# Performance work log

Measured on AMD Instinct MI355X. Metric: run time of the kernel, lower is better.

## Reference

```python
import math
import jax, jax.numpy as jnp
from jax import lax
import numpy as np

D_MODEL = 1024
BATCH = 16
SEQ = 2048
DEPTH = 4

PLE_DIM = 256
D_FF = 2816
RMS_EPS = 1e-6
N_BRANCH = 3
MIX_W = 512

HG_HEADS = 8
HG_DK = 64
HG_DV = 64
HG_CHUNK = 64
NSA_HEADS = 8
NSA_KV_HEADS = 2
NSA_HD = 64
CMP_LEN = 32
CMP_STRIDE = 16
CMP_HIDDEN = 128
SLC_BLOCK = 64
SLC_TOPN = 8
SLC_QBLOCK = 64
WIN = 256
WIN_QBLOCK = 128
RW_HEADS = 8
RW_HD = 64
RW_DECAY_LORA = 64
RW_A_LORA = 64
RW_GATE_LORA = 128
RW_GN_EPS = 64e-5
REL_BUCKETS = 32
REL_MAX_DIST = 128

HG_W = HG_HEADS * HG_DK
NSA_W = NSA_HEADS * NSA_HD
NSA_KV_W = NSA_KV_HEADS * NSA_HD
RW_W = RW_HEADS * RW_HD
RW_SIZES = (RW_W, RW_W, RW_W, RW_DECAY_LORA, RW_A_LORA, RW_GATE_LORA)
RW_COLS = 3 * RW_W + RW_DECAY_LORA + RW_A_LORA + RW_GATE_LORA
IN_SIZES = (HG_W, HG_W, HG_W, HG_W, NSA_W, NSA_KV_W, NSA_KV_W, NSA_KV_W, NSA_KV_W, NSA_KV_W, NSA_KV_W, 3 * NSA_HEADS, RW_COLS, N_BRANCH * D_MODEL)
IN_COLS = 4 * HG_W + NSA_W + 6 * NSA_KV_W + 3 * NSA_HEADS + RW_COLS + N_BRANCH * D_MODEL


def _split(t, sizes):
    return jnp.split(t, np.cumsum(sizes)[:-1].tolist(), axis=-1)


def rmsnorm(x, g, eps=RMS_EPS):
    xf = x.astype(jnp.float32)
    y = xf * lax.rsqrt(jnp.mean(xf * xf, axis=-1, keepdims=True) + eps)
    return (y * g.astype(jnp.float32)).astype(x.dtype)


def swiglu(x, w_gu, w_d):
    gate, up = jnp.split(x @ w_gu, 2, axis=-1)
    return (jax.nn.silu(gate) * up) @ w_d


def t5_bucket(n):
    n = jnp.maximum(n, 0)
    max_exact = REL_BUCKETS // 2
    nf = jnp.maximum(n, 1).astype(jnp.float32)
    large = max_exact + (jnp.log(nf / max_exact) / math.log(REL_MAX_DIST / max_exact) * (REL_BUCKETS - max_exact)).astype(jnp.int32)
    large = jnp.minimum(large, REL_BUCKETS - 1)
    return jnp.where(n < max_exact, n, large)


def masked_softmax(logits, mask):
    logits = jnp.where(mask, logits.astype(jnp.float32), -jnp.inf)
    m = jnp.max(logits, axis=-1, keepdims=True)
    m = jnp.where(jnp.isfinite(m), m, 0.0)
    e = jnp.exp(logits - m)
    return e / jnp.maximum(jnp.sum(e, axis=-1, keepdims=True), 1e-30)


def hgrn2(q_raw, f_raw, i_raw, g_raw, lb, norm_g):
    B, S, _ = q_raw.shape
    H, C = HG_HEADS, HG_CHUNK
    N = S // C
    f32 = jnp.float32
    z = f_raw.astype(f32)
    lb = jnp.maximum(lb, 0.0)
    log_f = jnp.logaddexp(jax.nn.log_sigmoid(z), jnp.log(lb) + jax.nn.log_sigmoid(-z))
    k = (1.0 - lb) * jax.nn.sigmoid(-z)
    q = jax.nn.silu(q_raw.astype(f32))
    v = i_raw.astype(f32)

    def chunks(t, d):
        return t.reshape(B, N, C, H, d).transpose(1, 0, 3, 2, 4)

    causal = jnp.tril(jnp.ones((C, C), dtype=bool))[:, :, None]

    def step(state, inp):
        qc, kc, vc, lfc = inp
        b = jnp.cumsum(lfc, axis=2)
        decay = jnp.exp(jnp.where(causal, b[:, :, :, None, :] - b[:, :, None, :, :], -jnp.inf))
        scores = jnp.sum(qc[:, :, :, None, :] * kc[:, :, None, :, :] * decay, axis=-1)
        o = scores @ vc + jnp.einsum("bhtd,bhde->bhte", qc * jnp.exp(b), state)
        b_end = b[:, :, -1:, :]
        state = jnp.exp(b_end[:, :, 0, :, None]) * state + jnp.einsum("bhsd,bhse->bhde", kc * jnp.exp(b_end - b), vc)
        return state, o

    state0 = jnp.zeros((B, H, HG_DK, HG_DV), f32)
    _, o = lax.scan(step, state0, (chunks(q, HG_DK), chunks(k, HG_DK), chunks(v, HG_DV), chunks(log_f, HG_DK)))
    o = o.transpose(1, 0, 3, 2, 4).reshape(B, S, H, HG_DV)
    o = o * lax.rsqrt(jnp.mean(o * o, axis=-1, keepdims=True) + RMS_EPS) * norm_g.astype(f32).reshape(H, HG_DV)
    o = o.reshape(B, S, H * HG_DV) * jax.nn.silu(g_raw.astype(f32))
    return o.astype(q_raw.dtype)


def nsa(q_raw, k_cmp, v_cmp, k_slc, v_slc, k_win, v_win, gate_raw, pe, w1, w2, rel_bias):
    B, S, _ = q_raw.shape
    G, HPG, Dh = NSA_KV_HEADS, NSA_HEADS // NSA_KV_HEADS, NSA_HD
    q = q_raw.reshape(B, S, G, HPG, Dh) * (Dh ** -0.5)
    kv = lambda t: t.reshape(B, S, G, Dh)
    pos = jnp.arange(S)

    n_cmp = (S - CMP_LEN) // CMP_STRIDE + 1
    blk_idx = np.arange(n_cmp)[:, None] * CMP_STRIDE + np.arange(CMP_LEN)[None, :]

    def compress(t, pe_, w1_, w2_):
        blocks = t[:, blk_idx] + pe_[None, None, :, None, :]
        hid = jax.nn.silu(jnp.einsum("bnlgd,ldh->bngh", blocks, w1_.reshape(CMP_LEN, Dh, CMP_HIDDEN)))
        return hid @ w2_

    kc = compress(kv(k_cmp), pe[0], w1[0], w2[0])
    vc = compress(kv(v_cmp), pe[1], w1[1], w2[1])
    dist_c = pos[:, None] - jnp.asarray(blk_idx[:, -1])[None, :]
    bias_c = rel_bias[t5_bucket(dist_c)].reshape(S, n_cmp, G, HPG).transpose(2, 3, 0, 1)
    p_cmp = masked_softmax(jnp.einsum("bsghd,bngd->bghsn", q, kc) + bias_c, dist_c >= 0)
    o_cmp = jnp.einsum("bghsn,bngd->bsghd", p_cmp, vc.astype(jnp.float32))

    n_slc = S // SLC_BLOCK
    s_lo = np.arange(n_slc) * SLC_BLOCK
    cover = ((blk_idx[:, :1] <= (s_lo + SLC_BLOCK - 1)[None, :]) & (blk_idx[:, -1:] >= s_lo[None, :])).astype(np.float32)
    imp = jnp.einsum("bghsn,nm->bgsm", p_cmp, jnp.asarray(cover))
    cur = (pos // SLC_BLOCK)[:, None]
    blk = jnp.arange(n_slc)[None, :]
    forced = (blk == 0) | (blk == cur) | (blk == cur - 1)
    score = jnp.where(forced, jnp.inf, jnp.where(blk <= cur, imp, -jnp.inf))
    n_sel = min(SLC_TOPN, n_slc)
    _, sel = lax.top_k(score, n_sel)

    ks = kv(k_slc).reshape(B, n_slc, SLC_BLOCK, G, Dh).transpose(0, 3, 1, 2, 4)
    vs = kv(v_slc).reshape(B, n_slc, SLC_BLOCK, G, Dh).transpose(0, 3, 1, 2, 4)
    n_qb = S // SLC_QBLOCK
    q_b = q.reshape(B, n_qb, SLC_QBLOCK, G, HPG, Dh).transpose(1, 0, 2, 3, 4, 5)
    sel_b = sel.reshape(B, G, n_qb, SLC_QBLOCK, n_sel).transpose(2, 0, 1, 3, 4)
    qpos_b = pos.reshape(n_qb, SLC_QBLOCK)
    bi = jnp.arange(B)[:, None, None, None]
    gi = jnp.arange(G)[None, :, None, None]
    table_g = rel_bias.reshape(REL_BUCKETS, G, HPG).transpose(1, 0, 2)
    n_keys = n_sel * SLC_BLOCK

    def slc_block(args):
        qb, sb, qp = args
        kg = ks[bi, gi, sb].reshape(B, G, SLC_QBLOCK, n_keys, Dh)
        vg = vs[bi, gi, sb].reshape(B, G, SLC_QBLOCK, n_keys, Dh)
        kpos = (sb[..., None] * SLC_BLOCK + jnp.arange(SLC_BLOCK)).reshape(B, G, SLC_QBLOCK, n_keys)
        dist = qp[None, None, :, None] - kpos
        bias = table_g[gi, t5_bucket(dist)].transpose(0, 1, 4, 2, 3)
        logits = jnp.einsum("bqghd,bgqkd->bghqk", qb, kg) + bias
        pr = masked_softmax(logits, (dist >= 0)[:, :, None])
        return jnp.einsum("bghqk,bgqkd->bqghd", pr, vg.astype(jnp.float32))

    o_slc = lax.map(slc_block, (q_b, sel_b, qpos_b)).transpose(1, 0, 2, 3, 4, 5).reshape(B, S, G, HPG, Dh)

    nwb = S // WIN_QBLOCK
    nprev = WIN // WIN_QBLOCK
    kw_len = (nprev + 1) * WIN_QBLOCK

    def band(t):
        tb = jnp.pad(t.reshape(B, nwb, WIN_QBLOCK, G, Dh), ((0, 0), (nprev, 0), (0, 0), (0, 0), (0, 0)))
        return jnp.concatenate([tb[:, j:j + nwb] for j in range(nprev + 1)], axis=2)

    kwb, vwb = band(kv(k_win)), band(kv(v_win))
    ka = np.arange(kw_len)
    rel = nprev * WIN_QBLOCK + np.arange(WIN_QBLOCK)[:, None] - ka[None, :]
    kpos_w = (np.arange(nwb)[:, None] - nprev) * WIN_QBLOCK + ka[None, :]
    mask_w = ((rel >= 0) & (rel < WIN))[None] & (kpos_w >= 0)[:, None, :]
    bias_w = rel_bias[t5_bucket(jnp.asarray(rel))].reshape(WIN_QBLOCK, kw_len, G, HPG).transpose(2, 3, 0, 1)
    qw = q.reshape(B, nwb, WIN_QBLOCK, G, HPG, Dh)
    pw = masked_softmax(jnp.einsum("bnqghd,bnkgd->bnghqk", qw, kwb) + bias_w, jnp.asarray(mask_w)[None, :, None, None])
    o_win = jnp.einsum("bnghqk,bnkgd->bnqghd", pw, vwb.astype(jnp.float32)).reshape(B, S, G, HPG, Dh)

    g = jax.nn.sigmoid(gate_raw.astype(jnp.float32)).reshape(B, S, G, HPG, 3)
    o = g[..., 0:1] * o_cmp + g[..., 1:2] * o_slc + g[..., 2:3] * o_win
    return o.reshape(B, S, NSA_W).astype(q_raw.dtype)


def rwkv7(proj, mu, w0, wB, a0, aB, gB, k_k, k_a, r_k, ln_w, ln_b):
    B, S, _ = proj.shape
    H, N = RW_HEADS, RW_HD
    f32 = jnp.float32
    prev = jnp.pad(proj, ((0, 0), (1, 0), (0, 0)))[:, :-1]
    xm = proj + (prev - proj) * mu
    r, k, v, wl, al, gl = _split(xm, RW_SIZES)
    w = -jax.nn.softplus(-(w0 + jnp.tanh(wl) @ wB)) - 0.5
    decay = jnp.exp(-jnp.exp(w.astype(f32)))
    a = jax.nn.sigmoid(a0 + al @ aB)
    g = jax.nn.sigmoid(gl) @ gB
    hd = lambda t: t.astype(f32).reshape(B, S, H, N)
    kk = hd(k * k_k)
    kk = kk / jnp.maximum(jnp.sqrt(jnp.sum(kk * kk, axis=-1, keepdims=True)), 1e-12)
    k = k * (1.0 + (a - 1.0) * k_a)
    r_h, k_h, v_h, a_h, w_h = hd(r), hd(k), hd(v), hd(a), hd(decay)
    tm = lambda t: t.transpose(1, 0, 2, 3)

    def step(st, inp):
        r_t, w_t, k_t, v_t, kk_t, a_t = inp
        sa = jnp.einsum("bhvk,bhk->bhv", st, -kk_t)
        st = st * w_t[:, :, None, :] + sa[..., None] * (kk_t * a_t)[:, :, None, :] + v_t[..., None] * k_t[:, :, None, :]
        return st, jnp.einsum("bhvk,bhk->bhv", st, r_t)

    st0 = jnp.zeros((B, H, N, N), f32)
    _, y = lax.scan(step, st0, (tm(r_h), tm(w_h), tm(k_h), tm(v_h), tm(kk), tm(a_h)))
    y = y.transpose(1, 0, 2, 3)
    mean = jnp.mean(y, axis=-1, keepdims=True)
    var = jnp.mean(jnp.square(y - mean), axis=-1, keepdims=True)
    y = (y - mean) * lax.rsqrt(var + RW_GN_EPS) * ln_w.astype(f32).reshape(H, N) + ln_b.astype(f32).reshape(H, N)
    y = y + jnp.sum(r_h * k_h * r_k.astype(f32), axis=-1, keepdims=True) * v_h
    return (y.reshape(B, S, H * N) * g.astype(f32)).astype(proj.dtype)


def setup_inputs(seed: int = 0) -> dict:
    key = jax.random.key(seed)
    keys = iter(jax.random.split(key, 40))
    f32 = jnp.float32
    L, D = DEPTH, D_MODEL

    def nrm(shape, scale):
        return jax.random.normal(next(keys), shape, f32) * scale

# ... rest of the reference not shown
```

## Files before the change

kernel.hip:

```cpp
#include <hip/hip_runtime.h>
#include <hip/hip_cooperative_groups.h>
#include <cstdio>
namespace cg = cooperative_groups;

#define LAS __attribute__((address_space(3)))
#define DI __device__ __forceinline__
typedef unsigned short bf16_t;
typedef short bf16x8 __attribute__((ext_vector_type(8)));
typedef float f32x4 __attribute__((ext_vector_type(4)));
typedef float f32x2 __attribute__((ext_vector_type(2)));
typedef float f32x16 __attribute__((ext_vector_type(16)));
typedef unsigned u32x4 __attribute__((ext_vector_type(4)));
typedef unsigned u32x2 __attribute__((ext_vector_type(2)));

constexpr int T_TOK = 32768, SEQ = 2048, NB = 16, DM = 1024, DFF = 2816, DEPTH = 4;
constexpr int PLD = 8448;
constexpr int C_HQ = 0, C_HF = 512, C_HI = 1024, C_HG = 1536, C_NQ = 2048, C_KC = 2560, C_VC = 2688, C_KS = 2816, C_VS = 2944,
              C_KW = 3072, C_VW = 3200, C_NG = 3328, C_RW = 3352, C_MG = 5376, IN_REAL = 5144, IN_COLS = 8216;
enum { I_X = 0, I_P, I_F1N, I_F1GU, I_F1D, I_MIXN, I_WIN, I_HGLB, I_HGN, I_PE, I_CW1, I_CW2, I_RELB, I_MU, I_W0, I_WB, I_A0, I_AB, I_GB,
       I_KK, I_KA, I_RK, I_LNW, I_LNB, I_WBR, I_WOUT, I_F2N, I_F2GU, I_F2D, I_PLEN, I_PLEG, I_PLEW, I_FINN, N_INPUTS };

constexpr size_t WS_BAR = 0;
constexpr size_t WS_PEB = 16384;
constexpr size_t WS_WBF = 20480;
constexpr size_t E_GU1 = 0, E_D1 = E_GU1 + 5632ull * 1024, E_IN = E_D1 + 1024ull * 2816, E_BR = E_IN + 8448ull * 1024, E_OUT = E_BR + 3ull * 1024 * 512,
                 E_GU2 = E_GU1, E_D2 = E_D1  , E_PG = E_OUT + 1024ull * 1024, E_PW = E_PG + 1024ull * 1024,
                 E_C1 = E_PW + 1024ull * 256, E_LORA = E_C1 + 2ull * 256 * 1024, E_END = E_LORA + 1536ull * 256;
constexpr size_t WS_UN = WS_WBF + E_END * 2;
constexpr size_t WS_ORW = WS_UN + (size_t)T_TOK * 1024 * 2;
constexpr size_t WS_XK = WS_ORW + (size_t)T_TOK * 512 * 2;
constexpr size_t WS_XV = WS_XK + 4096ull * 1024 * 2;
constexpr size_t WS_P01 = WS_XV + 4096ull * 1024 * 2;
constexpr size_t WS_KC = WS_P01 + 2ull * 4096 * 256 * 4;
constexpr size_t WS_LACT = WS_KC + 2ull * 16 * 2 * 128 * 64 * 4;
constexpr size_t WS_PROJ = WS_LACT + (size_t)T_TOK * 256 * 2;
constexpr size_t WS_END = WS_PROJ + (size_t)T_TOK * PLD * 2;
constexpr size_t WS_ACT = WS_PROJ;
constexpr size_t WS_PB = WS_PROJ + 200ull * 1024 * 1024;
constexpr size_t WS_TMP = WS_PROJ + 256ull * 1024 * 1024;
constexpr int LDS_BYTES = 144 * 1024;

struct Params {
    const float* in[N_INPUTS];
    float* out;
    unsigned char* ws;
    int ph_lo, ph_hi;
};
typedef const Params __attribute__((address_space(4)))* CP;

DI int tid_() { int t = threadIdx.x; asm volatile("" : "+v"(t)); return t; }
DI int bid_() { int b = blockIdx.x; asm volatile("" : "+s"(b)); return b; }
typedef __bf16 bf16v2 __attribute__((ext_vector_type(2)));
DI float bf2f(bf16_t b) { return __uint_as_float(((unsigned)b) << 16); }
DI unsigned pack2(float lo, float hi) { const f32x2 v = {lo, hi}; return __builtin_bit_cast(unsigned, __builtin_convertvector(v, bf16v2)); }
DI bf16_t f2bf(float f) { return (bf16_t)(pack2(f, 0.f) & 0xFFFFu); }
DI float sigmoidf_(float x) { return __builtin_amdgcn_rcpf(1.0f + __builtin_amdgcn_exp2f(-1.4426950408889634f * x)); }
DI float siluf_(float x) { return x * __builtin_amdgcn_rcpf(1.0f + __builtin_amdgcn_exp2f(-1.4426950408889634f * x)); }
DI float shfl_xor_(float v, int mask, int lane) { return __int_as_float(__builtin_amdgcn_ds_bpermute((lane ^ mask) << 2, __float_as_int(v))); }
DI float dppf_(float v, int) { return v; }
#define DPPF(v, ctrl) __int_as_float(__builtin_amdgcn_mov_dpp(__float_as_int(v), ctrl, 0xF, 0xF, true))
DI float wave_sum(float v) {
    v += DPPF(v, 0xB1); v += DPPF(v, 0x4E); v += DPPF(v, 0x141); v += DPPF(v, 0x140);
    const float s0 = __int_as_float(__builtin_amdgcn_readlane(__float_as_int(v), 0)), s1 = __int_as_float(__builtin_amdgcn_readlane(__float_as_int(v), 16));
    const float s2 = __int_as_float(__builtin_amdgcn_readlane(__float_as_int(v), 32)), s3 = __int_as_float(__builtin_amdgcn_readlane(__float_as_int(v), 48));
    return (s0 + s1) + (s2 + s3);
}

namespace pg8 {
constexpr int BM = 256, BK = 64, HALF = 128, HTB = HALF * BK * 2, STAGE_BYTES = 8 * HTB, NXCD = 8, WGM = 8;
DI int lds_byte(int r, int c) { const int st = (r >> 4) * 2 + (c >> 5), rr = r & 15, cc = c & 31, ob = rr * 64 + cc * 2; return st * 1024 + (ob ^ (((ob >> 9) & 1) << 5)); }
DI void stage_rc(int b, int& R, int& C) { const int st = b / 1024, sb = b % 1024, swz = sb ^ (((sb >> 9) & 1) << 5); R = (st >> 1) * 16 + swz / 64; C = (st & 1) * 32 + (swz % 64) / 2; }
DI int perm32(int rho) { const int n = rho >> 4, i = rho & 15; return 8 * (i >> 2) + 4 * n + (i & 3); }
struct Unit { int pm, pn; };
struct Gemm { const bf16_t* A; const bf16_t* Bt; int M, N, K, lda; };
struct StaticOrder {
    int nM, nN, nwg, G, c;
    DI void init(int M, int N, int G_, int c_) { nM = M / BM; nN = N / BM; nwg = nM * nN; G = G_; c = c_; }
    DI bool next(int i, Unit& u) const {
        const long L = (long)i * G + c; if (L >= nwg) return false;
        int wgid = (int)L; { const int q = nwg / NXCD, r = nwg % NXCD, xcd = wgid % NXCD, off = wgid / NXCD; wgid = (xcd < r ? xcd * (q + 1) : r * (q + 1) + (xcd - r) * q) + off; }
        const int nig = WGM * nN, gid = wgid / nig, fm = gid * WGM, gsz = (nM - fm) < WGM ? (nM - fm) : WGM;
        u.pm = fm + ((wgid % nig) % gsz); u.pn = (wgid % nig) / gsz; return true;
    }
};

template <class Epi>
DI void gemm_phase(LAS unsigned char* lds, const Gemm g, const StaticOrder& S, const Epi& E) {
    int tid = tid_();
    const int wid = __builtin_amdgcn_readfirstlane(tid >> 6), lane = tid & 63, wr = wid >> 2, wc = wid & 3, fr = lane & 15, fq = lane >> 4;
    const int K = g.K, nt = K / BK, lda = g.lda;
    unsigned voffA[2], voffB[2];
#pragma unroll
    for (int i = 0; i < 2; ++i) { int R, C; stage_rc(tid * 16 + i * 8192, R, C); const int Rb = Epi::PERM ? ((R & ~31) + perm32(R & 31)) : R;
        voffA[i] = (unsigned)(R * lda + C) * 2u; voffB[i] = (unsigned)(Rb * K + C) * 2u; }
    const size_t kstep = (size_t)(BK * 2);
    const size_t hstepA = (size_t)HALF * lda * 2, hstepB = (size_t)HALF * K * 2;
    const size_t tstepA = 2 * hstepA, tstepB = 2 * hstepB;
    const unsigned ldsw = (unsigned)wid * 1024u;
    const int aoff = lds_byte(wr * 64 + fr, fq * 8), boff = lds_byte(wc * 32 + fr, fq * 8);
#define PG8_SA(b, h) (((b) * 2 + (h)) * HTB)
#define PG8_SB(b, h) ((4 + (b) * 2 + (h)) * HTB)
#define PG8_STAGE(bufoff, gbase, voff) do { _Pragma("unroll") for (int _i = 0; _i < 2; ++_i) \
        __builtin_amdgcn_global_load_lds((const unsigned*)((const char*)(gbase) + (voff)[_i]), (LAS unsigned*)(lds + (bufoff) + ldsw + _i * 8192), 16, 0, 0); } while (0)
#define PG8_LDA(dst, b, h) do { _Pragma("unroll") for (int m = 0; m < 4; ++m) _Pragma("unroll") for (int k = 0; k < 2; ++k) dst[m][k] = *(const LAS bf16x8*)(lds + PG8_SA(b, h) + aoff + m * 2048 + k * 1024); } while (0)
#define PG8_LDB(dst, b, h) do { _Pragma("unroll") for (int n = 0; n < 2; ++n) _Pragma("unroll") for (int k = 0; k < 2; ++k) dst[n][k] = *(const LAS bf16x8*)(lds + PG8_SB(b, h) + boff + n * 2048 + k * 1024); } while (0)
#define PG8_MMA(ai, bj, At, Bt) do { __builtin_amdgcn_s_setprio(1); _Pragma("unroll") for (int m = 0; m < 4; ++m) _Pragma("unroll") for (int n = 0; n < 2; ++n) _Pragma("unroll") for (int k = 0; k < 2; ++k) \
        acc[ai][bj][m][n] = __builtin_amdgcn_mfma_f32_16x16x32_bf16(Bt[n][k], At[m][k], acc[ai][bj][m][n], 0, 0, 0); __builtin_amdgcn_s_setprio(0); } while (0)
#define PG8_WAIT_V(n) asm volatile("s_waitcnt vmcnt(" #n ")" ::: "memory")
#define PG8_WAIT_L(n) asm volatile("s_waitcnt lgkmcnt(" #n ")" ::: "memory")
#define PG8_BAR __builtin_amdgcn_s_barrier()
#define PG8_SCHED __builtin_amdgcn_sched_barrier(0)
    Unit cur, nxt; int ui = 0;
    if (!S.next(0, cur)) return;
    f32x4 acc[2][2][4][2];
#pragma unroll
    for (int a = 0; a < 2; ++a)
#pragma unroll
        for (int b = 0; b < 2; ++b)
#pragma unroll
            for (int m = 0; m < 4; ++m)
#pragma unroll
                for (int n = 0; n < 2; ++n) acc[a][b][m][n] = (f32x4){0.f, 0.f, 0.f, 0.f};
    bf16x8 At[4][2], B0[2][2], B1[2][2];
    const char* cA = (const char*)g.A + (size_t)cur.pm * tstepA; const char* cB = (const char*)g.Bt + (size_t)cur.pn * tstepB;
    PG8_STAGE(PG8_SB(0, 0), cB, voffB); PG8_STAGE(PG8_SA(0, 0), cA, voffA); PG8_STAGE(PG8_SB(0, 1), cB + hstepB, voffB); PG8_STAGE(PG8_SA(0, 1), cA + hstepA, voffA);
    if (wr == 1) PG8_BAR;
    PG8_WAIT_V(4); PG8_BAR;
    PG8_STAGE(PG8_SB(1, 0), cB + kstep, voffB); PG8_STAGE(PG8_SA(1, 0), cA + kstep, voffA); PG8_STAGE(PG8_SB(1, 1), cB + hstepB + kstep, voffB);
    PG8_WAIT_V(6); PG8_BAR;
    for (;;) {
        const bool has_next = S.next(ui + 1, nxt);
        const char* nA = has_next ? (const char*)g.A + (size_t)nxt.pm * tstepA : cA; const char* nB = has_next ? (const char*)g.Bt + (size_t)nxt.pn * tstepB : cB;
        for (int t = 0; t < nt; t += 2) {
            const bool last = (t == nt - 2);
            const char* a1 = cA + (size_t)(t + 1) * kstep;
            const char* a2 = last ? nA : cA + (size_t)(t + 2) * kstep; const char* b2 = last ? nB : cB + (size_t)(t + 2) * kstep;
            const char* a3 = a2 + kstep; const char* b3 = b2 + kstep;
            PG8_LDB(B0, 0, 0); PG8_SCHED; PG8_LDA(At, 0, 0); PG8_STAGE(PG8_SA(1, 1), a1 + hstepA, voffA);
            PG8_WAIT_L(8); PG8_BAR; PG8_WAIT_L(0); PG8_MMA(0, 0, At, B0); PG8_BAR; PG8_SCHED;
            PG8_LDB(B1, 0, 1); PG8_STAGE(PG8_SB(0, 0), b2, voffB);
            PG8_BAR; PG8_WAIT_L(0); PG8_MMA(0, 1, At, B1); PG8_BAR;
            PG8_LDA(At, 0, 1); PG8_STAGE(PG8_SA(0, 0), a2, voffA);
            PG8_BAR; PG8_WAIT_L(0); PG8_MMA(1, 0, At, B0); PG8_BAR; PG8_SCHED;
            PG8_STAGE(PG8_SB(0, 1), b2 + hstepB, voffB);
            PG8_WAIT_V(6); PG8_BAR; PG8_MMA(1, 1, At, B1); PG8_BAR;
            PG8_LDB(B0, 1, 0); PG8_SCHED; PG8_LDA(At, 1, 0); PG8_STAGE(PG8_SA(0, 1), a2 + hstepA, voffA);
            PG8_WAIT_L(8); PG8_BAR; PG8_WAIT_L(0); PG8_MMA(0, 0, At, B0); PG8_BAR; PG8_SCHED;
            PG8_LDB(B1, 1, 1); PG8_STAGE(PG8_SB(1, 0), b3, voffB);
            PG8_BAR; PG8_WAIT_L(0); PG8_MMA(0, 1, At, B1); PG8_BAR;
            PG8_LDA(At, 1, 1); PG8_STAGE(PG8_SA(1, 0), a3, voffA);
// ... 264 lines not shown

DI float dpp_xor1(float v) { return __int_as_float(__builtin_amdgcn_mov_dpp(__float_as_int(v), 0xB1, 0xF, 0xF, true)); }
DI float dpp_xor2(float v) { return __int_as_float(__builtin_amdgcn_mov_dpp(__float_as_int(v), 0x4E, 0xF, 0xF, true)); }
DI float dpp_hmir(float v) { return __int_as_float(__builtin_amdgcn_mov_dpp(__float_as_int(v), 0x141, 0xF, 0xF, true)); }
DI float red8(float v) { v += dpp_xor1(v); v += dpp_xor2(v); v += dpp_hmir(v); return v; }

__device__ __forceinline__ void rwkv_scan(unsigned char* smem, CP p, int L, int b, int h) {
    constexpr int BUF_F = 6 * 2048 + 64 + 2048;
    const int tid = tid_(), c = tid & 63, wv = tid >> 6, C = h * 64 + c, lane = c;
    const float* mu = p->in[I_MU] + (size_t)L * 1792;
    const float mu_r = mu[C], mu_k = mu[512 + C], mu_v = mu[1024 + C];
    const float w0 = p->in[I_W0][L * 512 + C], a0 = p->in[I_A0][L * 512 + C];
    const float k_k = p->in[I_KK][L * 512 + C], k_a = p->in[I_KA][L * 512 + C], r_k = p->in[I_RK][L * 512 + C], ln_w = p->in[I_LNW][L * 512 + C], ln_b = p->in[I_LNB][L * 512 + C];
    const bf16_t* base = (const bf16_t*)(p->ws + WS_PROJ) + (size_t)b * SEQ * PLD + C_RW + C;
    const bf16_t* ewa = (const bf16_t*)(p->ws + WS_UN) + (size_t)b * SEQ * 1024 + C;
    bf16_t* obase = (bf16_t*)(p->ws + WS_ORW) + (size_t)b * SEQ * 512 + C;
    const int kp = lane & 7, vr = lane >> 3, vrow = wv * 8 + vr;
    f32x2 S0 = {0.f, 0.f}, S1 = {0.f, 0.f}, S2 = {0.f, 0.f}, S3 = {0.f, 0.f};
    bf16_t pr[4], pk[4], pv[4], pe[4], pa[4], pg[4], qr, qk, qv;
#define RW_PREFETCH(T0) do { const int s0_ = (T0) + wv * 4; \
        _Pragma("unroll") for (int i = 0; i < 4; ++i) { const bf16_t* row = base + (size_t)(s0_ + i) * PLD; pr[i] = row[0]; pk[i] = row[512]; pv[i] = row[1024]; \
            pe[i] = ewa[(size_t)(s0_ + i) * 1024]; pa[i] = ewa[(size_t)(s0_ + i) * 1024 + 512]; pg[i] = obase[(size_t)(s0_ + i) * 512]; } \
        if (s0_ > 0) { const bf16_t* row = base + (size_t)(s0_ - 1) * PLD; qr = row[0]; qk = row[512]; qv = row[1024]; } else { qr = 0; qk = 0; qv = 0; } } while (0)
    RW_PREFETCH(0);
    __syncthreads();
    for (int blk = 0; blk < SEQ / 32; ++blk) {
        float* Bf = (float*)smem + (blk & 1) * BUF_F;
        float* Wd = Bf; float* NKK = Bf + 2048; float* AB = Bf + 4096; float* KX = Bf + 6144; float* WR = Bf + 8192; float* VS = Bf + 10240; float* SC = Bf + 12288; float* YS = Bf + 12352;
        float bon[4], gv[4];
        { float rp = bf2f(qr), kq = bf2f(qk), vp = bf2f(qv);
#pragma unroll
          for (int i = 0; i < 4; ++i) { const int t = wv * 4 + i;
              const float r1 = bf2f(pr[i]), k1 = bf2f(pk[i]), v1 = bf2f(pv[i]);
              const float r = r1 + (rp - r1) * mu_r, k = k1 + (kq - k1) * mu_k, v = v1 + (vp - v1) * mu_v; rp = r1; kq = k1; vp = v1;
              const float decay = __expf(-0.6065306597f * sigmoidf_(w0 + bf2f(pe[i]))), a = sigmoidf_(a0 + bf2f(pa[i])); gv[i] = bf2f(pg[i]);
              const float kkv = k * k_k; const float ssq = wave_sum(kkv * kkv); const float kkn = kkv / fmaxf(sqrtf(ssq), 1e-12f);
              const float kx = k * (1.0f + (a - 1.0f) * k_a), ab = kkn * a;
              const float br = wave_sum(ab * r), kr = wave_sum(kx * r); bon[i] = wave_sum(r * kx * r_k);
              Wd[t * 64 + c] = decay; NKK[t * 64 + c] = -kkn; AB[t * 64 + c] = ab; KX[t * 64 + c] = kx; WR[t * 64 + c] = decay * r; VS[t * 64 + c] = v;
              if (c == 0) { SC[t * 2] = br; SC[t * 2 + 1] = kr; } } }
        __syncthreads();
        if (blk + 1 < SEQ / 32) RW_PREFETCH((blk + 1) * 32);
#define RW_LOAD(T, w0v, w1v, n0, n1, b0, b1, x0, x1, q0, q1, vv, sc) do { const int o_ = (T) * 64 + kp * 8; \
            w0v = *(const f32x4*)(Wd + o_); w1v = *(const f32x4*)(Wd + o_ + 4); n0 = *(const f32x4*)(NKK + o_); n1 = *(const f32x4*)(NKK + o_ + 4); \
            b0 = *(const f32x4*)(AB + o_); b1 = *(const f32x4*)(AB + o_ + 4); x0 = *(const f32x4*)(KX + o_); x1 = *(const f32x4*)(KX + o_ + 4); \
            q0 = *(const f32x4*)(WR + o_); q1 = *(const f32x4*)(WR + o_ + 4); vv = VS[(T) * 64 + vrow]; sc = *(const f32x2*)(SC + (T) * 2); } while (0)
        f32x4 cw0, cw1, cn0, cn1, cb0, cb1, cx0, cx1, cq0, cq1; float cvv; f32x2 csc;
        RW_LOAD(0, cw0, cw1, cn0, cn1, cb0, cb1, cx0, cx1, cq0, cq1, cvv, csc);
#pragma nounroll
        for (int t8 = 0; t8 < 4; ++t8) {
            float ykeep = 0.f;
#pragma unroll
            for (int j = 0; j < 8; ++j) {
                const int t = t8 * 8 + j;
                const f32x4 w0v = cw0, w1v = cw1, n0 = cn0, n1 = cn1, b0 = cb0, b1 = cb1, x0 = cx0, x1 = cx1, q0 = cq0, q1 = cq1; const float vv = cvv; const f32x2 sc = csc;
                { const int tn = (t + 1) & 31; RW_LOAD(tn, cw0, cw1, cn0, cn1, cb0, cb1, cx0, cx1, cq0, cq1, cvv, csc); }
                const f32x2 sa2 = S0 * (f32x2){n0[0], n0[1]} + S1 * (f32x2){n0[2], n0[3]} + S2 * (f32x2){n1[0], n1[1]} + S3 * (f32x2){n1[2], n1[3]};
                const f32x2 y2 = S0 * (f32x2){q0[0], q0[1]} + S1 * (f32x2){q0[2], q0[3]} + S2 * (f32x2){q1[0], q1[1]} + S3 * (f32x2){q1[2], q1[3]};
                float sa = sa2[0] + sa2[1], yy = y2[0] + y2[1];
                sa += dpp_xor1(sa); yy += dpp_xor1(yy); sa += dpp_xor2(sa); yy += dpp_xor2(yy); sa += dpp_hmir(sa); yy += dpp_hmir(yy);
                const f32x2 sav = {sa, sa}, vv2 = {vv, vv};
                S0 = S0 * (f32x2){w0v[0], w0v[1]} + sav * (f32x2){b0[0], b0[1]} + vv2 * (f32x2){x0[0], x0[1]};
                S1 = S1 * (f32x2){w0v[2], w0v[3]} + sav * (f32x2){b0[2], b0[3]} + vv2 * (f32x2){x0[2], x0[3]};
                S2 = S2 * (f32x2){w1v[0], w1v[1]} + sav * (f32x2){b1[0], b1[1]} + vv2 * (f32x2){x1[0], x1[1]};
                S3 = S3 * (f32x2){w1v[2], w1v[3]} + sav * (f32x2){b1[2], b1[3]} + vv2 * (f32x2){x1[2], x1[3]};
                const float y = yy + sa * sc[0] + vv * sc[1];
                ykeep = (kp == j) ? y : ykeep;
            }
            YS[(t8 * 8 + kp) * 64 + vrow] = ykeep;
        }
#undef RW_LOAD
        __syncthreads();
#pragma unroll
        for (int i = 0; i < 4; ++i) { const int t = wv * 4 + i;
            const float y = YS[t * 64 + c]; const float mean = wave_sum(y) * (1.0f / 64.0f); const float dlt = y - mean;
            const float var = wave_sum(dlt * dlt) * (1.0f / 64.0f);
            float yn = dlt * rsqrtf(var + 64e-5f) * ln_w + ln_b; yn += bon[i] * VS[t * 64 + c];
            obase[(size_t)(blk * 32 + t) * 512] = f2bf(yn * gv[i]); }
    }
#undef RW_PREFETCH
    __syncthreads();
}

#define MFMA32(a, b, c) __builtin_amdgcn_mfma_f32_32x32x16_bf16((a), (b), (c), 0, 0, 0)
constexpr int KTS = 72;
DI bf16x8 pack8(float a0, float a1, float a2, float a3, float a4, float a5, float a6, float a7) {
    u32x4 w; w.x = pack2(a0, a1); w.y = pack2(a2, a3); w.z = pack2(a4, a5); w.w = pack2(a6, a7); return __builtin_bit_cast(bf16x8, w); }
DI bf16x8 ld_vfrag(const bf16_t* vt, int off) { const u32x2 lo = *(const u32x2*)(vt + off), hi = *(const u32x2*)(vt + off + 8); u32x4 w; w.x = lo.x; w.y = lo.y; w.z = hi.x; w.w = hi.y; return __builtin_bit_cast(bf16x8, w); }

struct FlashState { f32x16 o0, o1; float m, l; };

DI void flash_update(FlashState& st, f32x16& sc0, f32x16& sc1, const bf16_t* VT, int vs, int qi, int hl) {
    float mt = -INFINITY;
#pragma unroll
    for (int i = 0; i < 16; ++i) mt = fmaxf(mt, fmaxf(sc0[i], sc1[i]));
    mt = fmaxf(mt, shfl_xor_(mt, 32, qi + 32 * hl));
    const float mnew = fmaxf(st.m, mt), muse = (mnew == -INFINITY) ? 0.f : mnew;
    const float alpha = __builtin_amdgcn_exp2f(st.m - muse);
    float ls = 0.f;
#pragma unroll
    for (int i = 0; i < 16; ++i) { sc0[i] = __builtin_amdgcn_exp2f(sc0[i] - muse); sc1[i] = __builtin_amdgcn_exp2f(sc1[i] - muse); ls += sc0[i] + sc1[i]; }
    st.l = st.l * alpha + ls; st.m = mnew;
    st.o0 *= alpha; st.o1 *= alpha;
#pragma unroll
    for (int s = 0; s < 2; ++s) {
        const bf16x8 p0 = pack8(sc0[8 * s], sc0[8 * s + 1], sc0[8 * s + 2], sc0[8 * s + 3], sc0[8 * s + 4], sc0[8 * s + 5], sc0[8 * s + 6], sc0[8 * s + 7]);
        const bf16x8 p1 = pack8(sc1[8 * s], sc1[8 * s + 1], sc1[8 * s + 2], sc1[8 * s + 3], sc1[8 * s + 4], sc1[8 * s + 5], sc1[8 * s + 6], sc1[8 * s + 7]);
        st.o0 = MFMA32(ld_vfrag(VT, qi * vs + 16 * s + 4 * hl), p0, st.o0);
        st.o1 = MFMA32(ld_vfrag(VT, (32 + qi) * vs + 16 * s + 4 * hl), p0, st.o1);
        st.o0 = MFMA32(ld_vfrag(VT, qi * vs + 32 + 16 * s + 4 * hl), p1, st.o0);
        st.o1 = MFMA32(ld_vfrag(VT, (32 + qi) * vs + 32 + 16 * s + 4 * hl), p1, st.o1);
    }
}
DI void qk_tile(const bf16_t* KT, const bf16x8 (&qf)[4], int qi, int hl, f32x16& sc0, f32x16& sc1) {
#pragma unroll
    for (int i = 0; i < 16; ++i) { sc0[i] = 0.f; sc1[i] = 0.f; }
#pragma unroll
    for (int s = 0; s < 4; ++s) {
        const bf16x8 k0 = *(const bf16x8*)(KT + qi * KTS + 16 * s + 8 * hl), k1 = *(const bf16x8*)(KT + (32 + qi) * KTS + 16 * s + 8 * hl);
        sc0 = MFMA32(k0, qf[s], sc0); sc1 = MFMA32(k1, qf[s], sc1);
    }
}
struct KVRegs { u32x4 k, v; };
DI void kv_fetch(KVRegs& r, const bf16_t* pb, int kcol, int vcol, int k0) {
    const int tid = tid_();
    const unsigned ok_ = (unsigned)((k0 + (tid >> 3)) * PLD + kcol + (tid & 7) * 8) * 2u, ov_ = (unsigned)((k0 + (tid & 63)) * PLD + vcol + (tid >> 6) * 8) * 2u;
    r.k = *(const u32x4*)((const char*)pb + ok_);
    r.v = *(const u32x4*)((const char*)pb + ov_);
}
DI void kv_store(const KVRegs& r, bf16_t* KT, bf16_t* VT) {
    const int tid = tid_();
    *(u32x4*)(KT + (tid >> 3) * KTS + (tid & 7) * 8) = r.k;
    const int key = tid & 63, ch = tid >> 6;
#pragma unroll
    for (int j = 0; j < 8; ++j) VT[(ch * 8 + j) * KTS + key] = (bf16_t)((j & 1) ? (r.v[j >> 1] >> 16) : (r.v[j >> 1] & 0xFFFFu));
}
template <bool LUTB, bool CAUSAL, bool WHI, bool SEL>
DI void mask_tile(f32x16& sc0, f32x16& sc1, const float* lut, int qpos, int k0, int hl, bool sel, float qs) {
    const float bfar = lut[128];
#pragma unroll
    for (int i = 0; i < 16; ++i) { const int kl = (i & 3) + 8 * (i >> 2) + 4 * hl;
        { const int dist = qpos - (k0 + kl); const float v = sc0[i] * qs + (LUTB ? lut[dist > 128 ? 128 : (dist < 0 ? 0 : dist)] : bfar);
          bool ok = true; if (CAUSAL) ok = ok && dist >= 0; if (WHI) ok = ok && dist < 256; if (SEL) ok = ok && sel; sc0[i] = ok ? v : -INFINITY; }
        { const int dist = qpos - (k0 + 32 + kl); const float v = sc1[i] * qs + (LUTB ? lut[dist > 128 ? 128 : (dist < 0 ? 0 : dist)] : bfar);
          bool ok = true; if (CAUSAL) ok = ok && dist >= 0; if (WHI) ok = ok && dist < 256; if (SEL) ok = ok && sel; sc1[i] = ok ? v : -INFINITY; } }
}

__device__ __forceinline__ void nsa_item(unsigned char* smem, CP p, int L, int b, int g, int qb, int ocol) {
    bf16_t* KT = (bf16_t*)smem;
    bf16_t* VT = (bf16_t*)(smem + 9216);
    float* LUT = (float*)(smem + 18432);
    unsigned* SELM = (unsigned*)(smem + 20736);
    unsigned* ORM = (unsigned*)(smem + 20992);
    float* PA = (float*)(smem + 21504);
    float* PBv = (float*)(smem + 54272);
    bf16_t* KT2 = (bf16_t*)(smem + 87040);
    bf16_t* VT2 = (bf16_t*)(smem + 105472);
    const int tid = tid_(), lane = tid & 63, wv = tid >> 6, hh = wv >> 1, qhalf = wv & 1, qi = lane & 31, hl = lane >> 5;
    const int ql = qhalf * 32 + qi, qpos = qb * 64 + ql, head = g * 4 + hh;
    bf16_t* pb = (bf16_t*)(p->ws + WS_PROJ) + (size_t)b * SEQ * PLD;
    bf16_t* qrow = pb + (size_t)qpos * PLD;
    __syncthreads();
    for (int i = tid; i < 4 * 129; i += 512) { const int h2 = i / 129, dd = i % 129; int bk;
        if (dd < 16) bk = dd; else if (dd >= 128) bk = 31; else { bk = 16 + (int)(logf((float)dd / 16.0f) / 2.0794415416798357f * 16.0f); bk = bk > 31 ? 31 : bk; }
        LUT[h2 * 132 + dd] = p->in[I_RELB][bk * 8 + g * 4 + h2] * 1.4426950408889634f; }
    if (tid == 0) *ORM = 0u;
    if (tid < 64) SELM[tid] = 0u;
// ... 84 lines not shown
                else mask_tile<true, true, false, true>(sc0, sc1, lut, qpos, m * 64, hl, sel, QS);
                flash_update(st, sc0, sc1, VT, KTS, qi, hl);
            }
            __syncthreads();
            if (nm >= 0) kv_store(kr, KT, VT);
            __syncthreads();
            m = nm;
        }
        const float lt = st.l + shfl_xor_(st.l, 32, lane); const float sc = g1 / fmaxf(lt, 1e-30f);
#pragma unroll
        for (int i = 0; i < 16; ++i) { PARK[i * 64] += st.o0[i] * sc; PARK[(16 + i) * 64] += st.o1[i] * sc; }
    }
    {
        FlashState st;
#pragma unroll
        for (int i = 0; i < 16; ++i) { st.o0[i] = 0.f; st.o1[i] = 0.f; }
        st.m = -INFINITY; st.l = 0.f;
        KVRegs kr;
        int w = qb >= 4 ? 0 : 4 - qb;
        kv_fetch(kr, pb, C_KW + g * 64, C_VW + g * 64, qb * 64 - 256 + 64 * w); __syncthreads(); kv_store(kr, KT, VT); __syncthreads();
        for (; w < 5; ++w) {
            const int k0 = qb * 64 - 256 + 64 * w;
            if (w < 4) kv_fetch(kr, pb, C_KW + g * 64, C_VW + g * 64, k0 + 64);
            f32x16 sc0, sc1; qk_tile(KT, qf, qi, hl, sc0, sc1);
            if (w == 0) mask_tile<false, false, true, false>(sc0, sc1, lut, qpos, k0, hl, true, QS);
            else if (w == 1) mask_tile<false, false, false, false>(sc0, sc1, lut, qpos, k0, hl, true, QS);
            else if (w < 4) mask_tile<true, false, false, false>(sc0, sc1, lut, qpos, k0, hl, true, QS);
            else mask_tile<true, true, false, false>(sc0, sc1, lut, qpos, k0, hl, true, QS);
            flash_update(st, sc0, sc1, VT, KTS, qi, hl);
            __syncthreads();
            if (w < 4) kv_store(kr, KT, VT);
            __syncthreads();
        }
        const float lt = st.l + shfl_xor_(st.l, 32, lane); const float sc = g2 / fmaxf(lt, 1e-30f);
#pragma unroll
        for (int i = 0; i < 16; ++i) { fin0[i] = PARK[i * 64] + st.o0[i] * sc; fin1[i] = PARK[(16 + i) * 64] + st.o1[i] * sc; }
    }
#pragma unroll
    for (int i4 = 0; i4 < 4; ++i4) {
        u32x2 w0; w0.x = pack2(fin0[4 * i4], fin0[4 * i4 + 1]); w0.y = pack2(fin0[4 * i4 + 2], fin0[4 * i4 + 3]);
        u32x2 w1; w1.x = pack2(fin1[4 * i4], fin1[4 * i4 + 1]); w1.y = pack2(fin1[4 * i4 + 2], fin1[4 * i4 + 3]);
        *(u32x2*)(qrow + ocol + head * 64 + 8 * i4 + 4 * hl) = w0;
        *(u32x2*)(qrow + ocol + head * 64 + 32 + 8 * i4 + 4 * hl) = w1;
    }
}

constexpr int PH_PER_LAYER = 15, PH_TOTAL = DEPTH * PH_PER_LAYER + 1;
enum { S_PREP = 0, S_GU1, S_D1, S_NORM_MIX, S_WIN, S_CMP, S_LORA, S_SCAN, S_MERGE, S_OUT, S_NORM2, S_GU2, S_D2, S_NORM_PLE, S_PLEG, S_FINAL };

__device__ __forceinline__ void run_phase(unsigned char* smem, CP p, int ph) {
    const bool fin = (ph == DEPTH * PH_PER_LAYER);
    const int L = fin ? 0 : ph / PH_PER_LAYER; const int sub = fin ? S_FINAL : ph % PH_PER_LAYER;
    unsigned char* ws = p->ws; float* H = p->out;
    bf16_t* W = (bf16_t*)(ws + WS_WBF); bf16_t* UN = (bf16_t*)(ws + WS_UN); bf16_t* PROJ = (bf16_t*)(ws + WS_PROJ); bf16_t* ACT = (bf16_t*)(ws + WS_ACT);
    bf16_t* TMP = (bf16_t*)(ws + WS_TMP); bf16_t* PBF = (bf16_t*)(ws + WS_PB); bf16_t* ORW = (bf16_t*)(ws + WS_ORW);
    bf16_t* XK = (bf16_t*)(ws + WS_XK); bf16_t* XV = (bf16_t*)(ws + WS_XV); float* P01 = (float*)(ws + WS_P01);
    if (sub == S_PREP) convert_layer_weights(smem, p, L);
    if (sub == S_NORM_MIX) convert_ffn2_weights(smem, p, L);
    if (sub == S_NORM2) cvt_f32_bf16(p->in[I_P] + (size_t)L * T_TOK * 256, PBF, (size_t)T_TOK * 256 / 4);
    if (sub == S_CMP) lora_act(p, L);
    if (sub == S_LORA) finalize_cmp(smem, p, L);
    if (sub == S_NORM_PLE) { EpiBf16 e; e.O = TMP; run_gemm(smem, PBF, 256, W + E_PW, T_TOK, DM, 256, e); }
    if (sub == S_PREP || sub == S_NORM_MIX || sub == S_NORM2 || sub == S_NORM_PLE || sub == S_FINAL) {
        const float* hin = (sub == S_PREP && L == 0) ? p->in[I_X] : H; float* hcopy = (sub == S_PREP && L == 0) ? H : nullptr;
        const float* g = sub == S_PREP ? p->in[I_F1N] + L * DM : sub == S_NORM_MIX ? p->in[I_MIXN] + L * DM : sub == S_NORM2 ? p->in[I_F2N] + L * DM : sub == S_NORM_PLE ? p->in[I_PLEN] + L * DM : p->in[I_FINN];
        rmsnorm_rows(hin, hcopy, g, sub == S_FINAL ? nullptr : UN, sub == S_FINAL ? H : nullptr);
    } else if (sub == S_GU1 || sub == S_GU2) {
        EpiSwiglu e; e.O = ACT; run_gemm(smem, UN, DM, W + (sub == S_GU1 ? E_GU1 : E_GU2), T_TOK, 2 * DFF, DM, e);
    } else if (sub == S_D1 || sub == S_D2 || sub == S_OUT) {
        EpiResid e; e.H = H; e.scale = sub == S_OUT ? 1.0f : 0.5f;
        run_gemm(smem, sub == S_OUT ? UN : ACT, sub == S_OUT ? DM : DFF, W + (sub == S_D1 ? E_D1 : sub == S_D2 ? E_D2 : E_OUT), T_TOK, DM, sub == S_OUT ? DM : DFF, e);
    } else if (sub == S_WIN) {
        EpiProj e; e.O = PROJ; e.XK = XK; e.XV = XV; run_gemm(smem, UN, DM, W + E_IN, T_TOK, PLD, DM, e);
    } else if (sub == S_CMP) {
#pragma nounroll
        for (int kv = 0; kv < 2; ++kv) { EpiF32 e; e.C = P01 + (size_t)kv * 4096 * 256;
            run_gemm(smem, kv ? XV : XK, 1024, W + E_C1 + (size_t)kv * 256 * 1024, 4096, 256, 1024, e); }
    } else if (sub == S_LORA) {
        EpiLora e; e.EWA = UN; e.G = ORW;
        run_gemm(smem, (const bf16_t*)(ws + WS_LACT), 256, W + E_LORA, T_TOK, 1536, 256, e);
    } else if (sub == S_SCAN) {
        for (int item = bid_(); item < 256; item += gridDim.x) {
            __syncthreads();
            if (item < 128) rwkv_scan(smem, p, L, item >> 3, item & 7); else hgrn_scan(smem, p, L, (item - 128) >> 3, (item - 128) & 7);
        }
        unsigned* ctr = (unsigned*)(ws + 14336) + L * 64;
        volatile unsigned* slot = (volatile unsigned*)(smem + 141 * 1024);
        for (;;) {
            __syncthreads();
            if (tid_() == 0) *slot = __hip_atomic_fetch_add(ctr, 1u, __ATOMIC_RELAXED, __HIP_MEMORY_SCOPE_AGENT);
            __syncthreads();
            const unsigned idx = *slot;
            if (idx >= 1024u) break;
            const int bg = idx & 31, qb = 31 - (int)(idx >> 5);
            nsa_item(smem, p, L, bg >> 1, bg & 1, qb, C_NQ);
        }
    } else if (sub == S_MERGE) {
#pragma nounroll
        for (int j = 0; j < 3; ++j) { EpiMerge e; e.MRG = UN; e.PROJ = PROJ; e.J = j;
            const bf16_t* A = j == 0 ? PROJ + C_HQ : (j == 1 ? PROJ + C_NQ : ORW);
            run_gemm(smem, A, j == 2 ? 512 : PLD, W + E_BR + (size_t)j * 1024 * 512, T_TOK, DM, 512, e); }
    } else if (sub == S_PLEG) {
        EpiPleGate e; e.H = H; e.TMP = TMP; run_gemm(smem, UN, DM, W + E_PG, T_TOK, DM, DM, e);
    }
}

#define XB_TMO      128
#define XB_XCNT(j)  (256  + 64 * (j))
#define XB_XSUB(j)  (1280 + 64 * (j))
#define XB_XGEN(j)  (2304 + 64 * (j))
#define XB_TOP      3328
#define XB_TOPGEN   3392
#define XCD_BAR_WORDS 3456
#define XB_SPIN_CAP (1u << 20)
DI unsigned xb_ld(unsigned* p)              { return __hip_atomic_load(p, __ATOMIC_RELAXED, __HIP_MEMORY_SCOPE_AGENT); }
DI unsigned xb_add(unsigned* p, unsigned v) { return __hip_atomic_fetch_add(p, v, __ATOMIC_RELAXED, __HIP_MEMORY_SCOPE_AGENT); }
DI unsigned xb_xcc_id() { return (unsigned)__builtin_amdgcn_s_getreg((3 << 11) | 20) & 0xFu; }
#define XB_SPIN(cond, bar) do { unsigned _sp = 0; while (cond) { __builtin_amdgcn_s_sleep(1); \
    if ((++_sp & 255u) == 0u) { if (xb_ld(&(bar)[XB_TMO])) break; if (_sp > XB_SPIN_CAP) { atomicAdd(&(bar)[XB_TMO], 1u); break; } } } } while (0)
struct XcdBarrier { unsigned* bar; unsigned x; volatile LAS unsigned* st; };
DI XcdBarrier xcd_barrier_post(unsigned* bar, volatile LAS unsigned* st) {
    XcdBarrier b; b.bar = bar; b.x = xb_xcc_id(); b.st = st;
    if (threadIdx.x == 0) (void)xb_add(&bar[XB_XCNT(b.x)], 1u);
    return b;
}
DI void xcd_barrier_complete(unsigned* bar, unsigned x, unsigned& nloc, unsigned& nx) {
    const unsigned G = gridDim.x * gridDim.y * gridDim.z;
    unsigned sum, cnt, mine, sp = 0u;
    for (;;) {
        sum = 0u; cnt = 0u; mine = 0u;
#pragma unroll
        for (unsigned j = 0; j < 16; ++j) { const unsigned c = xb_ld(&bar[XB_XCNT(j)]); sum += c; cnt += (c > 0u) ? 1u : 0u; mine = (j == x) ? c : mine; }
        if (sum == G) break;
        __builtin_amdgcn_s_sleep(1);
        if ((++sp & 255u) == 0u) { if (xb_ld(&bar[XB_TMO])) break; if (sp > XB_SPIN_CAP) { atomicAdd(&bar[XB_TMO], 1u); break; } }
    }
    nloc = mine > 0u ? mine : 1u; nx = cnt > 0u ? cnt : 1u;
}
DI void xcd_barrier(const XcdBarrier& b) {
    asm volatile("s_waitcnt vmcnt(0)" ::: "memory");
    __syncthreads();
    if (threadIdx.x == 0) {
        unsigned* bar = b.bar;
        __builtin_amdgcn_s_waitcnt(0);
        unsigned nloc = b.st[0], nx = b.st[1];
        if (nloc == 0u) { xcd_barrier_complete(bar, b.x, nloc, nx); b.st[0] = nloc; b.st[1] = nx; }
        const unsigned old = xb_add(&bar[XB_XSUB(b.x)], 1u);
        const unsigned gen = old / nloc;
        if (old + 1u == (gen + 1u) * nloc) {
            __builtin_amdgcn_fence(__ATOMIC_RELEASE, "agent");
            asm volatile("s_waitcnt vmcnt(0)" ::: "memory");
            const unsigned og = xb_add(&bar[XB_TOP], 1u);
            const unsigned tg = og / nx;
            if (og + 1u == (tg + 1u) * nx) xb_add(&bar[XB_TOPGEN], 1u);
            else XB_SPIN(xb_ld(&bar[XB_TOPGEN]) == tg, bar);
            __builtin_amdgcn_fence(__ATOMIC_ACQUIRE, "agent");
            xb_add(&bar[XB_XGEN(b.x)], 1u);
            asm volatile("s_waitcnt vmcnt(0)" ::: "memory");
        } else {
            XB_SPIN(xb_ld(&bar[XB_XGEN(b.x)]) == gen, bar);
            __builtin_amdgcn_fence(__ATOMIC_ACQUIRE, "agent");
            asm volatile("s_waitcnt vmcnt(0)" ::: "memory");
        }
    }
    __syncthreads();
}

// ... 56 lines not shown
```

Measured before the change: 13.76 ms.

## Replace sequential RWKV-7 scan with chunkwise MFMA-based formulation

Swaps the per-token RWKV-7 state recurrence for a chunked form over 16-token chunks. Intra-chunk interactions and the 64x64 state update are done with 32x32x16 bf16 MFMA, plus a small triangular solve on one wave. The aim is to replace the long serial per-token state updates with fewer, matrix-core-friendly steps. In exchange the state and intermediates are rounded to bf16, cumulative-decay exponentials carry a risk of overflow or precision loss, and each chunk needs many block-wide barriers.

New measurement: 13.39 ms. -2.7%, faster.

```diff
diff --git a/kernel.hip b/kernel.hip
--- a/kernel.hip
+++ b/kernel.hip
@@ -66,6 +66,7 @@
     return (s0 + s1) + (s2 + s3);
 }
 
+#define MFMA32(a, b, c) __builtin_amdgcn_mfma_f32_32x32x16_bf16((a), (b), (c), 0, 0, 0)
 namespace pg8 {
 constexpr int BM = 256, BK = 64, HALF = 128, HTB = HALF * BK * 2, STAGE_BYTES = 8 * HTB, NXCD = 8, WGM = 8;
 DI int lds_byte(int r, int c) { const int st = (r >> 4) * 2 + (c >> 5), rr = r & 15, cc = c & 31, ob = rr * 64 + cc * 2; return st * 1024 + (ob ^ (((ob >> 9) & 1) << 5)); }
@@ -496,7 +497,125 @@
     __syncthreads();
 }
 
-#define MFMA32(a, b, c) __builtin_amdgcn_mfma_f32_32x32x16_bf16((a), (b), (c), 0, 0, 0)
+DI int crow16(int i, int hl) { return (i & 3) + 8 * (i >> 2) + 4 * hl; }
+__device__ __forceinline__ void rwkv_chunked(unsigned char* smem, CP p, int L, int b, int h) {
+    bf16_t* ZB = (bf16_t*)smem;
+    bf16_t* AR = (bf16_t*)(smem + 9216);
+    bf16_t* BKt = (bf16_t*)(smem + 13824);
+    bf16_t* UV = (bf16_t*)(smem + 18944);
+    bf16_t* MT1 = (bf16_t*)(smem + 24064);
+    bf16_t* MT2 = (bf16_t*)(smem + 25600);
+    float* EW = (float*)(smem + 27136);
+    bf16_t* BKr = (bf16_t*)(smem + 31232);
+    float* Mf = (float*)(smem + 48640);
+    float* Gs = (float*)(smem + 52864);
+    float* YS = (float*)(smem + 57216);
+    float* VS = (float*)(smem + 61312);
+    float* PC = (float*)(smem + 65408);
+    const int tid = tid_(), c = tid & 63, wv = tid >> 6, C = h * 64 + c, lane = c, qi = lane & 31, hl = lane >> 5;
+    const float* mu = p->in[I_MU] + (size_t)L * 1792;
+    const float mu_r = mu[C], mu_k = mu[512 + C], mu_v = mu[1024 + C];
+    const float w0 = p->in[I_W0][L * 512 + C], a0 = p->in[I_A0][L * 512 + C];
+    const float k_k = p->in[I_KK][L * 512 + C], k_a = p->in[I_KA][L * 512 + C], r_k = p->in[I_RK][L * 512 + C], ln_w = p->in[I_LNW][L * 512 + C], ln_b = p->in[I_LNB][L * 512 + C];
+    const bf16_t* base = (const bf16_t*)(p->ws + WS_PROJ) + (size_t)b * SEQ * PLD + C_RW + C;
+    const bf16_t* ewa = (const bf16_t*)(p->ws + WS_UN) + (size_t)b * SEQ * 1024 + C;
+    bf16_t* obase = (bf16_t*)(p->ws + WS_ORW) + (size_t)b * SEQ * 512 + C;
+    f32x16 zacc;
+#pragma unroll
+    for (int i = 0; i < 16; ++i) zacc[i] = 0.f;
+    for (int i = tid; i < 64 * 72; i += 512) ZB[i] = 0;
+    bf16_t pr[2], pk[2], pv[2], pe[2], pa[2], pg[2], qr, qk, qv;
+#define RC_PREFETCH(T0) do { const int s0_ = (T0) + wv * 2; \
+        _Pragma("unroll") for (int i = 0; i < 2; ++i) { const bf16_t* row = base + (size_t)(s0_ + i) * PLD; pr[i] = row[0]; pk[i] = row[512]; pv[i] = row[1024]; \
+            pe[i] = ewa[(size_t)(s0_ + i) * 1024]; pa[i] = ewa[(size_t)(s0_ + i) * 1024 + 512]; pg[i] = obase[(size_t)(s0_ + i) * 512]; } \
+        if (s0_ > 0) { const bf16_t* row = base + (size_t)(s0_ - 1) * PLD; qr = row[0]; qk = row[512]; qv = row[1024]; } else { qr = 0; qk = 0; qv = 0; } } while (0)
+    RC_PREFETCH(0);
+    __syncthreads();
+    for (int ch = 0; ch < SEQ / 16; ++ch) {
+        float bon[2], gv[2], r_[2], nk_[2], ab_[2], kx_[2], v_[2], ew_[2];
+        { float rp = bf2f(qr), kq = bf2f(qk), vp = bf2f(qv);
+#pragma unroll
+          for (int i = 0; i < 2; ++i) { const int t = wv * 2 + i;
+              const float r1 = bf2f(pr[i]), k1 = bf2f(pk[i]), v1 = bf2f(pv[i]);
+              const float r = r1 + (rp - r1) * mu_r, k = k1 + (kq - k1) * mu_k, v = v1 + (vp - v1) * mu_v; rp = r1; kq = k1; vp = v1;
+              const float ew = 0.6065306597f * sigmoidf_(w0 + bf2f(pe[i])), a = sigmoidf_(a0 + bf2f(pa[i])); gv[i] = bf2f(pg[i]);
+              const float kkv = k * k_k; const float ssq = wave_sum(kkv * kkv); const float kkn = kkv / fmaxf(sqrtf(ssq), 1e-12f);
+              const float kx = k * (1.0f + (a - 1.0f) * k_a);
+              bon[i] = wave_sum(r * kx * r_k);
+              r_[i] = r; nk_[i] = kkn; ab_[i] = kkn * a; kx_[i] = kx; v_[i] = v; ew_[i] = ew; EW[t * 64 + c] = ew; } }
+        __syncthreads();
+        if (ch + 1 < SEQ / 16) RC_PREFETCH((ch + 1) * 16);
+        { float ev[16];
+#pragma unroll
+          for (int j = 0; j < 16; ++j) ev[j] = EW[j * 64 + c];
+#pragma unroll
+          for (int i = 0; i < 2; ++i) { const int t = wv * 2 + i; float cum = 0.f;
+#pragma unroll
+            for (int j = 0; j < 16; ++j) cum += (j <= t) ? ev[j] : 0.f;
+            const float Pt = __expf(-cum), Pm = __expf(-(cum - ew_[i])), iP = __expf(cum);
+            const float al = -nk_[i] * Pm, rh = r_[i] * Pt, be = ab_[i] * iP, ka = kx_[i] * iP;
+            AR[t * 72 + c] = f2bf(al); AR[(16 + t) * 72 + c] = f2bf(rh); BKr[t * 72 + c] = f2bf(be); BKr[(16 + t) * 72 + c] = f2bf(ka);
+            BKt[c * 40 + t] = f2bf(be); BKt[c * 40 + 16 + t] = f2bf(ka);
+            UV[c * 40 + 16 + t] = f2bf(v_[i]); VS[t * 64 + c] = v_[i];
+            if (t == 15) PC[c] = Pt; } }
+        __syncthreads();
+        f32x16 acc;
+#pragma unroll
+        for (int i = 0; i < 16; ++i) acc[i] = 0.f;
+        if (wv == 0) {
+#pragma unroll
+            for (int s = 0; s < 4; ++s) acc = MFMA32(*(const bf16x8*)(BKr + qi * 72 + 16 * s + 8 * hl), *(const bf16x8*)(AR + qi * 72 + 16 * s + 8 * hl), acc);
+#pragma unroll
+            for (int i = 0; i < 16; ++i) { const int j = crow16(i, hl), n = qi; const float m = acc[i];
+                if (j < 16) { if (n < 16) Mf[j * 17 + n] = m; MT2[n * 24 + j] = f2bf((n >= 16 && j <= n - 16) ? m : 0.f); }
+                else { const int i2 = j - 16; const bool k1 = n < 16 ? (i2 < n) : (i2 <= n - 16); MT1[n * 24 + i2] = f2bf(k1 ? m : 0.f); } }
+        } else if (wv < 3) {
+            const int vb = wv - 1;
+#pragma unroll
+            for (int s = 0; s < 4; ++s) acc = MFMA32(*(const bf16x8*)(ZB + (32 * vb + qi) * 72 + 16 * s + 8 * hl), *(const bf16x8*)(AR + qi * 72 + 16 * s + 8 * hl), acc);
+        }
+        __syncthreads();
+        if (wv == 1 || wv == 2) { const int vb = wv - 1;
+            acc = MFMA32(*(const bf16x8*)(UV + (32 * vb + qi) * 40 + 16 + 8 * hl), *(const bf16x8*)(MT1 + qi * 24 + 8 * hl), acc);
+            if (qi < 16) {
+#pragma unroll
+                for (int i = 0; i < 16; ++i) Gs[(32 * vb + crow16(i, hl)) * 17 + qi] = acc[i]; }
+        }
+        __syncthreads();
+        if (wv == 0) {
+            float u[16];
+#pragma unroll
+            for (int t = 0; t < 16; ++t) { float x0 = Gs[lane * 17 + t], x1 = 0.f;
+#pragma unroll
+                for (int i = 0; i < t; ++i) { if (i & 1) x1 += u[i] * Mf[i * 17 + t]; else x0 += u[i] * Mf[i * 17 + t]; }
+                u[t] = x0 + x1; UV[lane * 40 + t] = f2bf(u[t]); }
+        }
+        __syncthreads();
+        if (wv == 1 || wv == 2) { const int vb = wv - 1;
+            acc = MFMA32(*(const bf16x8*)(UV + (32 * vb + qi) * 40 + 8 * hl), *(const bf16x8*)(MT2 + qi * 24 + 8 * hl), acc);
+            if (qi >= 16) {
+#pragma unroll
+                for (int i = 0; i < 16; ++i) YS[(qi - 16) * 64 + 32 * vb + crow16(i, hl)] = acc[i]; }
+        }
+        if (wv >= 4) { const int vb = (wv >> 1) & 1, kb = wv & 1;
+#pragma unroll
+            for (int s = 0; s < 2; ++s) zacc = MFMA32(*(const bf16x8*)(UV + (32 * vb + qi) * 40 + 16 * s + 8 * hl), *(const bf16x8*)(BKt + (32 * kb + qi) * 40 + 16 * s + 8 * hl), zacc);
+            const float pc = PC[32 * kb + qi];
+#pragma unroll
+            for (int i = 0; i < 16; ++i) { zacc[i] *= pc; ZB[(32 * vb + crow16(i, hl)) * 72 + 32 * kb + qi] = f2bf(zacc[i]); }
+        }
+        __syncthreads();
+#pragma unroll
+        for (int i = 0; i < 2; ++i) { const int t = wv * 2 + i;
+            const float y = YS[t * 64 + c]; const float mean = wave_sum(y) * (1.0f / 64.0f); const float dlt = y - mean;
+            const float var = wave_sum(dlt * dlt) * (1.0f / 64.0f);
+            float yn = dlt * rsqrtf(var + 64e-5f) * ln_w + ln_b; yn += bon[i] * VS[t * 64 + c];
+            obase[(size_t)(ch * 16 + t) * 512] = f2bf(yn * gv[i]); }
+        __syncthreads();
+    }
+#undef RC_PREFETCH
+}
+
 constexpr int KTS = 72;
 DI bf16x8 pack8(float a0, float a1, float a2, float a3, float a4, float a5, float a6, float a7) {
     u32x4 w; w.x = pack2(a0, a1); w.y = pack2(a2, a3); w.z = pack2(a4, a5); w.w = pack2(a6, a7); return __builtin_bit_cast(bf16x8, w); }
@@ -747,7 +866,7 @@
     } else if (sub == S_SCAN) {
         for (int item = bid_(); item < 256; item += gridDim.x) {
             __syncthreads();
-            if (item < 128) rwkv_scan(smem, p, L, item >> 3, item & 7); else hgrn_scan(smem, p, L, (item - 128) >> 3, (item - 128) & 7);
+            if (item < 128) rwkv_chunked(smem, p, L, item >> 3, item & 7); else hgrn_scan(smem, p, L, (item - 128) >> 3, (item - 128) & 7);
         }
         unsigned* ctr = (unsigned*)(ws + 14336) + L * 64;
         volatile unsigned* slot = (volatile unsigned*)(smem + 141 * 1024);
```
